# Optimization experiments

Measured on AMD Instinct MI355X. Metric: run time of the kernel, lower is better.

## Reference

```python
import math
import jax, jax.numpy as jnp
from jax import lax
import numpy as np

D_MODEL = 1024
BATCH = 2
SEQ = 8192
DEPTH = 2

HEAD_DIM = 64
N_MIX_HEADS = D_MODEL // HEAD_DIM
MIX_WIDTH = N_MIX_HEADS * HEAD_DIM
FOX_HEADS = N_MIX_HEADS // 4
NSA_HEADS = N_MIX_HEADS // 2
DIFF_HEADS = N_MIX_HEADS - FOX_HEADS - NSA_HEADS
FOX_W = FOX_HEADS * HEAD_DIM
NSA_W = NSA_HEADS * HEAD_DIM
DIFF_QK_DIM = HEAD_DIM // 2
DIFF_V_DIM = HEAD_DIM
DIFF_W = DIFF_HEADS * DIFF_V_DIM
NSA_KV_GROUPS = 2
NSA_HPG = NSA_HEADS // NSA_KV_GROUPS
NSA_KV_W = NSA_KV_GROUPS * HEAD_DIM
CMP_LEN = 32
CMP_STRIDE = 16
CMP_HIDDEN = 2 * HEAD_DIM
SEL_BLOCK = 64
SEL_TOPK = 16
WINDOW = 512
Q_BLOCK = 128
ROPE_THETA = 10000.0
LN_EPS = 1e-5
RMS_EPS = 1e-5
NEG_INF = -1e30
FORCE_SCORE = 1e30
DEEPNORM_ALPHA = (2 * DEPTH) ** 0.25
DEEPNORM_BETA = (8 * DEPTH) ** -0.25

SPLITS = (
    ('fox_q', FOX_W, False), ('fox_k', FOX_W, False), ('fox_v', FOX_W, True),
    ('fox_f', FOX_HEADS, False), ('fox_z', FOX_W, False),
    ('nsa_q', NSA_W, False),
    ('nsa_k_cmp', NSA_KV_W, False), ('nsa_v_cmp', NSA_KV_W, True),
    ('nsa_k_sel', NSA_KV_W, False), ('nsa_v_sel', NSA_KV_W, True),
    ('nsa_k_win', NSA_KV_W, False), ('nsa_v_win', NSA_KV_W, True),
    ('nsa_gate', 3 * NSA_HEADS, False), ('nsa_z', NSA_W, False),
    ('diff_q', DIFF_HEADS * 2 * DIFF_QK_DIM, False), ('diff_k', DIFF_HEADS * 2 * DIFF_QK_DIM, False),
    ('diff_v', DIFF_W, True), ('diff_z', DIFF_W, False),
)
IN_WIDTH = sum(w for _, w, _ in SPLITS)


def split_columns(proj):
    offsets, acc = [], 0
    for _, w, _ in SPLITS[:-1]:
        acc += w
        offsets.append(acc)
    parts = jnp.split(proj, offsets, axis=-1)
    return {name: part for (name, _, _), part in zip(SPLITS, parts)}


def masked_softmax(logits, mask):
    logits = jnp.where(mask, logits.astype(jnp.float32), NEG_INF)
    return jax.nn.softmax(logits, axis=-1) * mask


def rope(x):
    S, d = x.shape[1], x.shape[-1]
    half = d // 2
    inv = ROPE_THETA ** (-(jnp.arange(half, dtype=jnp.float32) * 2.0 / d))
    ang = jnp.arange(S, dtype=jnp.float32)[:, None] * inv[None, :]
    shape = (1, S) + (1,) * (x.ndim - 3) + (half,)
    cos, sin = jnp.cos(ang).reshape(shape), jnp.sin(ang).reshape(shape)
    x1 = x[..., :half].astype(jnp.float32)
    x2 = x[..., half:].astype(jnp.float32)
    return jnp.concatenate([x1 * cos - x2 * sin, x2 * cos + x1 * sin], axis=-1).astype(x.dtype)


def layer_norm(x, g, b):
    xf = x.astype(jnp.float32)
    mu = jnp.mean(xf, axis=-1, keepdims=True)
    var = jnp.mean(jnp.square(xf - mu), axis=-1, keepdims=True)
    return ((xf - mu) * lax.rsqrt(var + LN_EPS) * g + b).astype(x.dtype)


def rms_norm(x, g):
    xf = x.astype(jnp.float32)
    return (xf * lax.rsqrt(jnp.mean(jnp.square(xf), axis=-1, keepdims=True) + RMS_EPS) * g).astype(x.dtype)


def fox_attention(q, k, v, log_f):
    B, H, S, dk = q.shape
    c = jnp.cumsum(log_f, axis=-1)
    scale = dk ** -0.5
    key_pos = jnp.arange(S)

    def block(i):
        s0 = i * Q_BLOCK
        t = s0 + jnp.arange(Q_BLOCK)
        qb = lax.dynamic_slice_in_dim(q, s0, Q_BLOCK, axis=2)
        cq = lax.dynamic_slice_in_dim(c, s0, Q_BLOCK, axis=2)
        logits = (jnp.einsum('bhqd,bhkd->bhqk', qb, k).astype(jnp.float32) * scale
                  + cq[..., None] - c[:, :, None, :])
        p = masked_softmax(logits, key_pos[None, :] <= t[:, None]).astype(v.dtype)
        return jnp.einsum('bhqk,bhkd->bhqd', p, v)

    out = lax.map(block, jnp.arange(S // Q_BLOCK))
    return out.transpose(1, 0, 3, 2, 4).reshape(B, S, H * dk)


def diff_attention(q, k, v, lam):
    B, H, _, S, dq = q.shape
    scale = dq ** -0.5
    key_pos = jnp.arange(S)

    def block(i):
        s0 = i * Q_BLOCK
        t = s0 + jnp.arange(Q_BLOCK)
        qb = lax.dynamic_slice_in_dim(q, s0, Q_BLOCK, axis=3)
        logits = jnp.einsum('bhcqd,bhckd->bhcqk', qb, k).astype(jnp.float32) * scale
        p = masked_softmax(logits, key_pos[None, :] <= t[:, None])
        a = (p[:, :, 0] - lam * p[:, :, 1]).astype(v.dtype)
        return jnp.einsum('bhqk,bhkd->bhqd', a, v)

    out = lax.map(block, jnp.arange(S // Q_BLOCK))
    return out.transpose(1, 0, 3, 2, 4).reshape(B, S, H, v.shape[-1])


def compress(tok, pos_emb, w1, w2):
    B, S, G, dk = tok.shape
    n_cmp = (S - CMP_LEN) // CMP_STRIDE + 1
    idx = CMP_STRIDE * jnp.arange(n_cmp)[:, None] + jnp.arange(CMP_LEN)[None, :]
    blocks = tok[:, idx] + pos_emb[None, None, :, None, :]
    blocks = blocks.transpose(0, 3, 1, 2, 4).reshape(B, G, n_cmp, CMP_LEN * dk)
    return jax.nn.silu(blocks @ w1) @ w2


def gather_blocks(blocks, idx):
    return jax.vmap(jax.vmap(lambda blk, ix: blk[ix]))(blocks, idx)


def nsa_attention(q, k_cmp, v_cmp, k_sel, v_sel, k_win, v_win, gates,
                  pos_k, pos_v, w1_k, w2_k, w1_v, w2_v):
    B, S, H, dk = q.shape
    G, hpg = NSA_KV_GROUPS, NSA_HPG
    scale = dk ** -0.5
    qg = q.reshape(B, S, G, hpg, dk).transpose(0, 2, 3, 1, 4)
    gg = gates.reshape(B, S, G, hpg, 3).transpose(0, 2, 3, 1, 4)
    kc = compress(k_cmp, pos_k, w1_k, w2_k)
    vc = compress(v_cmp, pos_v, w1_v, w2_v)
    n_cmp = kc.shape[2]
    cmp_start = CMP_STRIDE * jnp.arange(n_cmp)
    cmp_end = cmp_start + CMP_LEN - 1
    n_slc = S // SEL_BLOCK
    n_sel = min(SEL_TOPK, n_slc)
    ksb = k_sel.reshape(B, n_slc, SEL_BLOCK, G, dk).transpose(0, 3, 1, 2, 4)
    vsb = v_sel.reshape(B, n_slc, SEL_BLOCK, G, dk).transpose(0, 3, 1, 2, 4)
    sel_start = SEL_BLOCK * jnp.arange(n_slc)
    overlap = (jnp.clip(jnp.minimum(cmp_start[:, None] + CMP_LEN, sel_start[None, :] + SEL_BLOCK)
                        - jnp.maximum(cmp_start[:, None], sel_start[None, :]), 0)
               .astype(jnp.float32) / CMP_LEN)
    j = jnp.arange(n_slc)
    pad = ((0, 0), (0, 0), (WINDOW, 0), (0, 0))
    kwp = jnp.pad(k_win.transpose(0, 2, 1, 3), pad)
    vwp = jnp.pad(v_win.transpose(0, 2, 1, 3), pad)

    def block(i):
        s0 = i * Q_BLOCK
        t = s0 + jnp.arange(Q_BLOCK)
        qb = lax.dynamic_slice_in_dim(qg, s0, Q_BLOCK, axis=3)
        gb = lax.dynamic_slice_in_dim(gg, s0, Q_BLOCK, axis=3)
        s_c = jnp.einsum('bghqd,bgnd->bghqn', qb, kc).astype(jnp.float32) * scale
        p_c = masked_softmax(s_c, cmp_end[None, :] <= t[:, None])
        o_c = jnp.einsum('bghqn,bgnd->bghqd', p_c.astype(vc.dtype), vc)
        imp = jnp.einsum('bghqn,nj->bgqj', p_c, overlap)
        cur = t // SEL_BLOCK
        valid = j[None, :] * SEL_BLOCK <= t[:, None]
        forced = (j[None, :] == 0) | (j[None, :] == cur[:, None]) | (j[None, :] == cur[:, None] - 1)
        score = jnp.where(valid, jnp.where(forced, FORCE_SCORE, imp), NEG_INF)
        _, idx = lax.top_k(score, n_sel)
        ks = gather_blocks(ksb, idx)
        vs = gather_blocks(vsb, idx)
        tok_pos = idx[..., None] * SEL_BLOCK + jnp.arange(SEL_BLOCK)
        m_s = (tok_pos <= t[None, None, :, None, None]).reshape(B, G, 1, Q_BLOCK, n_sel * SEL_BLOCK)
        s_s = (jnp.einsum('bghqd,bgqnld->bghqnl', qb, ks).astype(jnp.float32)
               .reshape(B, G, hpg, Q_BLOCK, n_sel * SEL_BLOCK) * scale)
        p_s = masked_softmax(s_s, m_s)
        o_s = jnp.einsum('bghqm,bgqmd->bghqd', p_s.astype(vs.dtype),
                         vs.reshape(B, G, Q_BLOCK, n_sel * SEL_BLOCK, dk))
        kw = lax.dynamic_slice_in_dim(kwp, s0, Q_BLOCK + WINDOW, axis=2)
        vw = lax.dynamic_slice_in_dim(vwp, s0, Q_BLOCK + WINDOW, axis=2)
        kpos = s0 - WINDOW + jnp.arange(Q_BLOCK + WINDOW)
        m_w = ((kpos[None, :] <= t[:, None]) & (t[:, None] - kpos[None, :] < WINDOW)
               & (kpos[None, :] >= 0))
        s_w = jnp.einsum('bghqd,bgkd->bghqk', qb, kw).astype(jnp.float32) * scale
        p_w = masked_softmax(s_w, m_w)
        o_w = jnp.einsum('bghqk,bgkd->bghqd', p_w.astype(vw.dtype), vw)
        return gb[..., 0:1] * o_c + gb[..., 1:2] * o_s + gb[..., 2:3] * o_w

    out = lax.map(block, jnp.arange(S // Q_BLOCK))
    return out.transpose(1, 0, 4, 2, 3, 5).reshape(B, S, H * dk)


def setup_inputs(seed: int = 0) -> dict:
    key = jax.random.key(seed)
    ks = jax.random.split(key, 20)
    nrm = lambda k, shape: jax.random.normal(k, shape, jnp.float32)
    col_scale = np.concatenate([np.full((w,), DEEPNORM_BETA if is_v else 1.0, np.float32)
                                for _, w, is_v in SPLITS])
    x = nrm(ks[0], (BATCH, SEQ, D_MODEL))
    w_in = nrm(ks[1], (DEPTH, D_MODEL, IN_WIDTH)) * (D_MODEL ** -0.5) * jnp.asarray(col_scale)
    b_fox_f = 4.0 + 0.1 * nrm(ks[2], (DEPTH, FOX_HEADS))
    cmp_pos_k = 0.1 * nrm(ks[3], (DEPTH, CMP_LEN, HEAD_DIM))
    cmp_pos_v = 0.1 * nrm(ks[4], (DEPTH, CMP_LEN, HEAD_DIM))
    cmp_w1_k = nrm(ks[5], (DEPTH, CMP_LEN * HEAD_DIM, CMP_HIDDEN)) * (CMP_LEN * HEAD_DIM) ** -0.5
    cmp_w2_k = nrm(ks[6], (DEPTH, CMP_HIDDEN, HEAD_DIM)) * CMP_HIDDEN ** -0.5
    cmp_w1_v = nrm(ks[7], (DEPTH, CMP_LEN * HEAD_DIM, CMP_HIDDEN)) * (CMP_LEN * HEAD_DIM) ** -0.5
    cmp_w2_v = nrm(ks[8], (DEPTH, CMP_HIDDEN, HEAD_DIM)) * CMP_HIDDEN ** -0.5
    lam_q1 = 0.1 * nrm(ks[9], (DEPTH, DIFF_QK_DIM))
    lam_k1 = 0.1 * nrm(ks[10], (DEPTH, DIFF_QK_DIM))
    lam_q2 = 0.1 * nrm(ks[11], (DEPTH, DIFF_QK_DIM))
    lam_k2 = 0.1 * nrm(ks[12], (DEPTH, DIFF_QK_DIM))
    diff_subln_g = 1.0 + 0.02 * nrm(ks[13], (DEPTH, DIFF_V_DIM))
    w_out = nrm(ks[14], (DEPTH, MIX_WIDTH, D_MODEL)) * (MIX_WIDTH ** -0.5) * DEEPNORM_BETA
    ln_g = 1.0 + 0.02 * nrm(ks[15], (DEPTH, D_MODEL))
    ln_b = 0.02 * nrm(ks[16], (DEPTH, D_MODEL))
# ... rest of the reference not shown
```

## Files before the change

### kernel.hip

```cpp
#include <hip/hip_runtime.h>
#include <hip/hip_cooperative_groups.h>
#include <stdint.h>
#include <cstdio>
namespace cg = cooperative_groups;

#ifndef COOP
#define COOP 1
#endif
#ifndef REPEAT
#define REPEAT 0
#endif

#define DI __device__ __forceinline__
typedef unsigned short bf16_t;
typedef short bf16x8 __attribute__((ext_vector_type(8)));
typedef short s16x4 __attribute__((ext_vector_type(4)));
typedef float f32x16 __attribute__((ext_vector_type(16)));
typedef float f32x4 __attribute__((ext_vector_type(4)));
typedef float f32x2 __attribute__((ext_vector_type(2)));
typedef unsigned u32x4 __attribute__((ext_vector_type(4)));
typedef unsigned u32x2 __attribute__((ext_vector_type(2)));
typedef __bf16 bf16x2_t __attribute__((ext_vector_type(2)));

#define MFMA32(a, b, c) __builtin_amdgcn_mfma_f32_32x32x16_bf16((a), (b), (c), 0, 0, 0)

constexpr int BATCH = 2, SEQ = 8192, DMODEL = 1024, MTOK = BATCH * SEQ, NIN = 3868, NPAD = 3968, DEPTH = 2;
constexpr float LOG2E = 1.4426950408889634f;
constexpr float NEGBIG = -1e30f;
constexpr float MINIT = -1e20f;
constexpr int NTHREADS = 256;

constexpr size_t MiB = 1u << 20;
constexpr size_t OFF_CTR = 0, OFF_LAM = 4096, OFF_B1 = 8192, OFF_BAR = 16384, CTL_ZERO_BYTES = 32768;
constexpr size_t OFF_ROPE64 = 1 * MiB, OFF_ROPE32 = 3 * MiB, OFF_WIN = 4 * MiB, OFF_WOUT = 20 * MiB, OFF_W1T = 24 * MiB;
constexpr size_t OFF_XB = 26 * MiB, OFF_G = 58 * MiB, OFF_MIX = 90 * MiB;
constexpr size_t OFF_QF = 122 * MiB, OFF_KF = 130 * MiB, OFF_VFT = 138 * MiB, OFF_QN = 146 * MiB;
constexpr size_t OFF_KCT = 162 * MiB, OFF_VCT = 166 * MiB, OFF_KS = 170 * MiB, OFF_VST = 174 * MiB, OFF_KW = 178 * MiB, OFF_VWT = 182 * MiB;
constexpr size_t OFF_QD = 186 * MiB, OFF_KD = 194 * MiB, OFF_VDT = 202 * MiB;
constexpr size_t OFF_LOGF = 210 * MiB, OFF_CUM = 210 * MiB + 256 * 1024, OFF_GATES = 211 * MiB;
constexpr size_t OFF_KC = 213 * MiB, OFF_VCC = 213 * MiB + 256 * 1024, WS_NEED = 214 * MiB;

constexpr int LDS_BYTES = 73728;
constexpr int ATT_BUF = 18944, ATT_V = 9216, ATT_C = 18432;
constexpr int LDS_IMP = 3 * ATT_BUF, LDS_SEL = LDS_BYTES - 512;
static_assert(LDS_IMP + 16384 <= LDS_SEL, "LDS map");
constexpr int GEMM_AB = 18432;

struct Params {
  const float *x, *w_in, *b_fox_f, *pos_k, *pos_v, *w1_k, *w2_k, *w1_v, *w2_v, *lq1, *lk1, *lq2, *lk2, *subln_g, *w_out, *ln_g, *ln_b;
  float* out;
  char* ws;
  long pad_;
};

DI unsigned short f2bf(float f) { unsigned u = __float_as_uint(f); return (unsigned short)((u + 0x7fffu + ((u >> 16) & 1u)) >> 16); }
DI unsigned pk2(float lo, float hi) { f32x2 v = {lo, hi}; bf16x2_t b = __builtin_convertvector(v, bf16x2_t); return __builtin_bit_cast(unsigned, b); }
DI float silu(float x) { return x / (1.f + __expf(-x)); }
DI float sigmoidf(float x) { return 1.f / (1.f + __expf(-x)); }
DI float ex2(float x) { return __builtin_amdgcn_exp2f(x); }
DI float xhalf_max(float v) { auto rr = __builtin_amdgcn_permlane32_swap(__float_as_uint(v), __float_as_uint(v), false, false); return fmaxf(__uint_as_float(rr[0]), __uint_as_float(rr[1])); }
DI float xhalf_sum(float v) { auto rr = __builtin_amdgcn_permlane32_swap(__float_as_uint(v), __float_as_uint(v), false, false); return __uint_as_float(rr[0]) + __uint_as_float(rr[1]); }
DI int crow(int i, int h) { return (i & 3) + 8 * (i >> 2) + 4 * h; }

DI int get_tid() { int t = threadIdx.x; asm volatile("" : "+v"(t)); return t; }
DI int orig_col(int n) {
  int s = n >> 6, c = n & 63;
  if (s < 4) return s * 64 + c;
  if (s < 8) return 256 + (s - 4) * 64 + c;
  if (s < 12) return 512 + (s - 8) * 64 + c;
  if (s < 16) return 772 + (s - 12) * 64 + c;
  if (s < 24) return 1028 + (s - 16) * 64 + c;
  if (s < 36) return 1540 + (s - 24) * 64 + c;
  if (s < 44) return 2332 + (s - 36) * 64 + c;
  if (s < 52) { int base = 2844 + (s - 44) * 64; int nt = c >> 5, r = c & 31, comp = r >> 4, i = r & 15; return base + comp * 32 + nt * 16 + i; }
  if (s < 60) return 3356 + (s - 52) * 64 + c;
  if (s == 60) { if (c < 4) return 768 + c; if (c < 28) return 2308 + (c - 4); return -1; }
  return -1;
}

DI void p0_prologue(const Params& P) {
  const long gtid = (long)blockIdx.x * NTHREADS + get_tid(), gsz = (long)gridDim.x * NTHREADS;
  char* ws = P.ws;
  if (gtid < DEPTH) {
    int l = (int)gtid; float a = 0.f, b = 0.f;
    for (int i = 0; i < 32; ++i) { a += P.lq1[l * 32 + i] * P.lk1[l * 32 + i]; b += P.lq2[l * 32 + i] * P.lk2[l * 32 + i]; }
    float lam_init = 0.8f - 0.6f * expf(-0.3f * (float)l);
    ((float*)(ws + OFF_LAM))[l] = expf(a) - expf(b) + lam_init;
    ((float*)(ws + OFF_LAM))[2 + l] = lam_init;
  }
  for (long it = gtid; it < DEPTH * 2 * 128; it += gsz) {
    int j = it & 127, kv = (it >> 7) & 1, l = (int)(it >> 8);
    const float* pos = (kv ? P.pos_v : P.pos_k) + (size_t)l * 2048;
    const float* w1 = (kv ? P.w1_v : P.w1_k) + (size_t)l * 2048 * 128;
    float a = 0.f;
    for (int k = 0; k < 2048; ++k) a += pos[k] * w1[(size_t)k * 128 + j];
    ((float*)(ws + OFF_B1))[it] = a;
  }
  for (long it = gtid; it < (long)SEQ * 48; it += gsz) {
    int s = (int)(it / 48), i = (int)(it % 48);
    float inv; f32x2* dst;
    if (i < 32) { inv = powf(10000.f, -((float)i * 2.0f / 64.f)); dst = (f32x2*)(ws + OFF_ROPE64) + (size_t)s * 32 + i; }
    else { int ii = i - 32; inv = powf(10000.f, -((float)ii * 2.0f / 32.f)); dst = (f32x2*)(ws + OFF_ROPE32) + (size_t)s * 16 + ii; }
    float ang = (float)s * inv;
    double t = (double)ang * 0.15915494309189535; double fr = t - floor(t); float f = (float)fr;
    f32x2 cs = {__builtin_amdgcn_cosf(f), __builtin_amdgcn_sinf(f)};
    *dst = cs;
  }
  for (long it = gtid; it < (long)DEPTH * 128 * NPAD; it += gsz) {
    int n = (int)(it % NPAD); int k8 = (int)((it / NPAD) & 127); int l = (int)(it / ((long)NPAD * 128));
    int oc = orig_col(n);
    u32x4 v = {0u, 0u, 0u, 0u};
    if (oc >= 0) { const float* src = P.w_in + (size_t)l * DMODEL * NIN + (size_t)(k8 * 8) * NIN + oc;
      float f[8];
#pragma unroll
      for (int j = 0; j < 8; ++j) f[j] = src[(size_t)j * NIN];
      v.x = pk2(f[0], f[1]); v.y = pk2(f[2], f[3]); v.z = pk2(f[4], f[5]); v.w = pk2(f[6], f[7]); }
    *(u32x4*)((bf16_t*)(ws + OFF_WIN) + ((size_t)l * NPAD + n) * DMODEL + k8 * 8) = v;
  }
  for (long it = gtid; it < (long)DEPTH * 128 * 1024; it += gsz) {
    int n = (int)(it & 1023); int k8 = (int)((it >> 10) & 127); int l = (int)(it >> 17);
    const float* src = P.w_out + (size_t)l * 1024 * 1024 + (size_t)(k8 * 8) * 1024 + n;
    float f[8];
#pragma unroll
    for (int j = 0; j < 8; ++j) f[j] = src[(size_t)j * 1024];
    u32x4 v; v.x = pk2(f[0], f[1]); v.y = pk2(f[2], f[3]); v.z = pk2(f[4], f[5]); v.w = pk2(f[6], f[7]);
    *(u32x4*)((bf16_t*)(ws + OFF_WOUT) + ((size_t)l * 1024 + n) * 1024 + k8 * 8) = v;
  }
  for (long it = gtid; it < (long)DEPTH * 2 * 256 * 128; it += gsz) {
    int j = (int)(it & 127); int k8 = (int)((it >> 7) & 255); int kv = (int)((it >> 15) & 1); int l = (int)(it >> 16);
    const float* src = (kv ? P.w1_v : P.w1_k) + (size_t)l * 2048 * 128 + (size_t)(k8 * 8) * 128 + j;
    float f[8];
#pragma unroll
    for (int jj = 0; jj < 8; ++jj) f[jj] = src[(size_t)jj * 128];
    u32x4 v; v.x = pk2(f[0], f[1]); v.y = pk2(f[2], f[3]); v.z = pk2(f[4], f[5]); v.w = pk2(f[6], f[7]);
    *(u32x4*)((bf16_t*)(ws + OFF_W1T) + (((size_t)l * 2 + kv) * 128 + j) * 2048 + k8 * 8) = v;
  }
  for (long it = gtid; it < (long)MTOK * DMODEL / 8; it += gsz) {
    const f32x4* src = (const f32x4*)P.x + it * 2; f32x4 a = src[0], b = src[1];
    u32x4 v; v.x = pk2(a[0], a[1]); v.y = pk2(a[2], a[3]); v.z = pk2(b[0], b[1]); v.w = pk2(b[2], b[3]);
    *((u32x4*)(ws + OFF_XB) + it) = v;
  }
}

DI void gemm_mainloop(const bf16_t* A, long lda, int a_row_max, const bf16_t* Bt, long ldb, int K, char* lds, f32x16 (&acc)[2][2]) {
  const int tid = get_tid(), lane = tid & 63, wave = tid >> 6, wm = wave >> 1, wn = wave & 1, r = lane & 31, h = lane >> 5;
#pragma unroll
  for (int a = 0; a < 2; ++a)
#pragma unroll
    for (int b = 0; b < 2; ++b)
#pragma unroll
      for (int i = 0; i < 16; ++i) acc[a][b][i] = 0.f;
  u32x4 ra0[4], rb0[4], ra1[4], rb1[4];
  const bf16_t* ap[4]; const bf16_t* bp[4]; int ldso[4];
#pragma unroll
  for (int p = 0; p < 4; ++p) { int id = tid + 256 * p, row = id >> 3, ch = id & 7; int ar = row < a_row_max ? row : a_row_max;
    ap[p] = A + (long)ar * lda + ch * 8; bp[p] = Bt + (long)row * ldb + ch * 8; ldso[p] = row * 144 + ch * 16; }
  const int nk = K >> 6;
#pragma unroll
  for (int p = 0; p < 4; ++p) { ra0[p] = *(const u32x4*)(ap[p]); rb0[p] = *(const u32x4*)(bp[p]); }
#pragma unroll
  for (int p = 0; p < 4; ++p) { ra1[p] = *(const u32x4*)(ap[p] + 64); rb1[p] = *(const u32x4*)(bp[p] + 64); }
  __syncthreads();
  const char* pa = lds + (64 * wm + r) * 144 + 16 * h; const char* pb = lds + GEMM_AB + (64 * wn + r) * 144 + 16 * h;
#define GEMM_STEP(RA, RB, SLOT, KT) do { \
    char* bufA = lds + (SLOT) * (2 * GEMM_AB); char* bufB = bufA + GEMM_AB; \
    _Pragma("unroll") for (int p = 0; p < 4; ++p) { *(u32x4*)(bufA + ldso[p]) = RA[p]; *(u32x4*)(bufB + ldso[p]) = RB[p]; } \
    __syncthreads(); \
    if ((KT) + 2 < nk) { _Pragma("unroll") for (int p = 0; p < 4; ++p) { RA[p] = *(const u32x4*)(ap[p] + ((KT) + 2) * 64); RB[p] = *(const u32x4*)(bp[p] + ((KT) + 2) * 64); } } \
    _Pragma("unroll") for (int ks = 0; ks < 4; ++ks) { \
      const char* qa = pa + (SLOT) * (2 * GEMM_AB) + ks * 32; const char* qb = pb + (SLOT) * (2 * GEMM_AB) + ks * 32; \
      bf16x8 a0 = *(const bf16x8*)(qa), a1 = *(const bf16x8*)(qa + 32 * 144); \
      bf16x8 b0 = *(const bf16x8*)(qb), b1 = *(const bf16x8*)(qb + 32 * 144); \
      acc[0][0] = MFMA32(a0, b0, acc[0][0]); acc[0][1] = MFMA32(a0, b1, acc[0][1]); \
      acc[1][0] = MFMA32(a1, b0, acc[1][0]); acc[1][1] = MFMA32(a1, b1, acc[1][1]); } } while (0)
  for (int kt = 0; kt < nk; kt += 2) {
    GEMM_STEP(ra0, rb0, 0, kt);
    GEMM_STEP(ra1, rb1, 1, kt + 1);
  }
#undef GEMM_STEP
}

DI bool xcd_tile(int i, int NT, int& mt, int& nt) {
  const int G = gridDim.x;
  if ((G & 7) == 0 && G >= 8) {
    const int x = blockIdx.x & 7, j = blockIdx.x >> 3, per = G >> 3;
    const int u = j + per * i; if (u >= 16 * NT) return false;
    const int grp = u / (8 * NT), v = u - grp * (8 * NT);
    mt = 16 * x + 8 * grp + (v & 7); nt = v >> 3; return true;
  }
  const int t = blockIdx.x + G * i; if (t >= 128 * NT) return false;
  mt = t / NT; nt = t - mt * NT; return true;
}

DI void epi_inproj(const Params& P, int l, const f32x16 (&acc)[2][2], int m0, int n0) {
  const int tid = get_tid(), lane = tid & 63, wave = tid >> 6, wm = wave >> 1, wn = wave & 1, r = lane & 31, h = lane >> 5;
  char* ws = P.ws;
  const int slot = (n0 >> 6) + wn;
  const int b = m0 >> 13;
  const int srow0 = (m0 & (SEQ - 1)) + 64 * wm;
  int cat = 0;
  int rope = 0; float scale = 1.f; bf16_t* dst = nullptr; int gcol = 0;
  const float QS = 0.125f * LOG2E;
  if (slot < 4) { cat = 1; scale = QS; dst = (bf16_t*)(ws + OFF_QF) + (size_t)(b * 4 + slot) * SEQ * 64; }
  else if (slot < 8) { cat = 1; dst = (bf16_t*)(ws + OFF_KF) + (size_t)(b * 4 + slot - 4) * SEQ * 64; }
  else if (slot < 12) { cat = 2; dst = (bf16_t*)(ws + OFF_VFT) + (size_t)(b * 4 + slot - 8) * SEQ * 64; }
  else if (slot < 16) { cat = 3; gcol = (slot - 12) * 64; }
  else if (slot < 24) { cat = 1; rope = 1; scale = QS; dst = (bf16_t*)(ws + OFF_QN) + (size_t)(b * 8 + slot - 16) * SEQ * 64; }
  else if (slot < 26) { cat = 1; rope = 1; dst = (bf16_t*)(ws + OFF_KCT) + (size_t)(b * 2 + slot - 24) * SEQ * 64; }
  else if (slot < 28) { cat = 1; dst = (bf16_t*)(ws + OFF_VCT) + (size_t)(b * 2 + slot - 26) * SEQ * 64; }
  else if (slot < 30) { cat = 1; rope = 1; dst = (bf16_t*)(ws + OFF_KS) + (size_t)(b * 2 + slot - 28) * SEQ * 64; }
  else if (slot < 32) { cat = 2; dst = (bf16_t*)(ws + OFF_VST) + (size_t)(b * 2 + slot - 30) * SEQ * 64; }
  else if (slot < 34) { cat = 1; rope = 1; dst = (bf16_t*)(ws + OFF_KW) + (size_t)(b * 2 + slot - 32) * SEQ * 64; }
  else if (slot < 36) { cat = 2; dst = (bf16_t*)(ws + OFF_VWT) + (size_t)(b * 2 + slot - 34) * SEQ * 64; }
  else if (slot < 44) { cat = 3; gcol = 256 + (slot - 36) * 64; }
  else if (slot < 48) { cat = 1; rope = 2; scale = 0.17677669529663687f * LOG2E; dst = (bf16_t*)(ws + OFF_QD) + (size_t)(b * 4 + slot - 44) * SEQ * 64; }
  else if (slot < 52) { cat = 1; rope = 2; dst = (bf16_t*)(ws + OFF_KD) + (size_t)(b * 4 + slot - 48) * SEQ * 64; }
  else if (slot < 56) { cat = 2; dst = (bf16_t*)(ws + OFF_VDT) + (size_t)(b * 4 + slot - 52) * SEQ * 64; }
  else if (slot < 60) { cat = 3; gcol = 768 + (slot - 56) * 64; }
  else if (slot == 60) cat = 4;

  if (cat == 1) {
    int c0 = r, c1 = 32 + r;
    if (rope == 2) { int comp = r >> 4, ii = r & 15; c0 = comp * 32 + ii; c1 = comp * 32 + 16 + ii; }
    const f32x2* tab = (rope == 1) ? ((const f32x2*)(ws + OFF_ROPE64) + r) : ((const f32x2*)(ws + OFF_ROPE32) + (r & 15));
    const int tstride = (rope == 1) ? 32 : 16;
#pragma unroll
    for (int mt = 0; mt < 2; ++mt)
#pragma unroll
      for (int i = 0; i < 16; ++i) {
        int s = srow0 + 32 * mt + crow(i, h);
        float v0 = acc[mt][0][i], v1 = acc[mt][1][i];
        if (rope) { f32x2 cs = tab[(size_t)s * tstride]; float y0 = v0 * cs[0] - v1 * cs[1], y1 = v1 * cs[0] + v0 * cs[1]; v0 = y0; v1 = y1; }
        v0 *= scale; v1 *= scale;
        dst[(size_t)s * 64 + c0] = f2bf(v0); dst[(size_t)s * 64 + c1] = f2bf(v1);
      }
  } else if (cat == 2) {
#pragma unroll
    for (int mt = 0; mt < 2; ++mt)
#pragma unroll
      for (int g = 0; g < 4; ++g) {
        int s = srow0 + 32 * mt + 8 * g + 4 * h;
#pragma unroll
        for (int nt = 0; nt < 2; ++nt) {
          u32x2 v; v.x = pk2(acc[mt][nt][4 * g], acc[mt][nt][4 * g + 1]); v.y = pk2(acc[mt][nt][4 * g + 2], acc[mt][nt][4 * g + 3]);
          *(u32x2*)(dst + (size_t)(32 * nt + r) * SEQ + s) = v;
        }
      }
  } else if (cat == 3) {
    bf16_t* G = (bf16_t*)(ws + OFF_G);
#pragma unroll
    for (int mt = 0; mt < 2; ++mt)
#pragma unroll
      for (int i = 0; i < 16; ++i) {
        size_t row = (size_t)m0 + 64 * wm + 32 * mt + crow(i, h);
        G[row * 1024 + gcol + r] = f2bf(silu(acc[mt][0][i])); G[row * 1024 + gcol + 32 + r] = f2bf(silu(acc[mt][1][i]));
      }
  } else if (cat == 4) {
    if (r < 28) {
      float bias = (r < 4) ? P.b_fox_f[l * 4 + r] : 0.f;
#pragma unroll
      for (int mt = 0; mt < 2; ++mt)
#pragma unroll
        for (int i = 0; i < 16; ++i) {
          int s = srow0 + 32 * mt + crow(i, h);
          float v = acc[mt][0][i];
          if (r < 4) { float xx = v + bias; float ls = fminf(xx, 0.f) - log1pf(expf(-fabsf(xx)));
            ((float*)(ws + OFF_LOGF))[(size_t)(b * 4 + r) * SEQ + s] = ls * LOG2E; }
          else ((float*)(ws + OFF_GATES))[((size_t)b * SEQ + s) * 24 + (r - 4)] = sigmoidf(v);
        }
    }
  }
}

DI void p1_inproj(const Params& P, int l, char* lds) {
  const bf16_t* A = (const bf16_t*)(P.ws + OFF_XB);
  const bf16_t* Bt = (const bf16_t*)(P.ws + OFF_WIN) + (size_t)l * NPAD * DMODEL;
  const int NT = NPAD / 128;
  int mt, nt;
  for (int i = 0; xcd_tile(i, NT, mt, nt); ++i) {
    f32x16 acc[2][2];
    gemm_mainloop(A + (size_t)mt * 128 * DMODEL, DMODEL, 127, Bt + (size_t)nt * 128 * DMODEL, DMODEL, DMODEL, lds, acc);
    epi_inproj(P, l, acc, mt * 128, nt * 128);
  }
}

DI void p4_outproj(const Params& P, int l, char* lds) {
  const bf16_t* A = (const bf16_t*)(P.ws + OFF_MIX);
  const bf16_t* Bt = (const bf16_t*)(P.ws + OFF_WOUT) + (size_t)l * 1024 * 1024;
  const float* xres = (l == 0) ? P.x : P.out;
  const float alpha = 1.4142135623730951f;
  const int tid = get_tid(), lane = tid & 63, wave = tid >> 6, wm = wave >> 1, wn = wave & 1, r = lane & 31, h = lane >> 5;
  int mt, nt;
  for (int i = 0; xcd_tile(i, 8, mt, nt); ++i) {
    f32x16 acc[2][2];
    gemm_mainloop(A + (size_t)mt * 128 * 1024, 1024, 127, Bt + (size_t)nt * 128 * 1024, 1024, 1024, lds, acc);
#pragma unroll
    for (int a = 0; a < 2; ++a)
#pragma unroll
      for (int bb = 0; bb < 2; ++bb)
#pragma unroll
        for (int i = 0; i < 16; ++i) {
          size_t row = (size_t)mt * 128 + 64 * wm + 32 * a + crow(i, h); int col = nt * 128 + 64 * wn + 32 * bb + r;
          P.out[row * 1024 + col] = alpha * xres[row * 1024 + col] + acc[a][bb][i];
        }
  }
}

DI void p5_ln(const Params& P, int l) {
  const int lane = get_tid() & 63, wave = get_tid() >> 6;
  const float* g = P.ln_g + l * 1024; const float* bb = P.ln_b + l * 1024;
  for (int row = blockIdx.x * 4 + wave; row < MTOK; row += gridDim.x * 4) {
    float* p = P.out + (size_t)row * 1024;
    f32x4 v[4]; float s = 0.f;
#pragma unroll
    for (int k = 0; k < 4; ++k) { v[k] = *(const f32x4*)(p + k * 256 + lane * 4); s += v[k][0] + v[k][1] + v[k][2] + v[k][3]; }
#pragma unroll
    for (int o = 32; o >= 1; o >>= 1) s += __shfl_xor(s, o);
    float mean = s * (1.f / 1024.f); float q = 0.f;
#pragma unroll
    for (int k = 0; k < 4; ++k)
#pragma unroll
      for (int e = 0; e < 4; ++e) { float d = v[k][e] - mean; q += d * d; }
#pragma unroll
    for (int o = 32; o >= 1; o >>= 1) q += __shfl_xor(q, o);
    float rstd = rsqrtf(q * (1.f / 1024.f) + 1e-5f);
#pragma unroll
    for (int k = 0; k < 4; ++k) {
      int c = k * 256 + lane * 4; f32x4 gg = *(const f32x4*)(g + c), bv = *(const f32x4*)(bb + c); f32x4 o;
#pragma unroll
      for (int e = 0; e < 4; ++e) o[e] = (v[k][e] - mean) * rstd * gg[e] + bv[e];
      *(f32x4*)(p + c) = o;
      if (l + 1 < DEPTH) {
// ... 258 lines not shown
  {
    const float m_fin = st.m, inv_l = st_invl(st);
    st_init(st);
    run_tiles<M_CMP2>(st, qf, src, 0, ntc, tq, twmax, 7, 0, nullptr, m_fin, inv_l, imp + ql, lds, tid, r, h);
  }
  __syncthreads();
  {
    const int q = tid >> 3, jg = tid & 7; const int t = t0 + q, cur = t >> 6;
    unsigned key[16];
#pragma unroll
    for (int e = 0; e < 16; ++e) { int j = 16 * jg + e; unsigned v = imp[j * 32 + q];
      bool valid = j <= cur, forced = (j == 0) || (j == cur) || (j == cur - 1);
      key[e] = !valid ? 0u : (forced ? (0xFFFFFF80u | (unsigned)(127 - j)) : ((v << 7) | (unsigned)(127 - j))); }
    unsigned sel = 0;
    for (int round = 0; round < 16; ++round) {
      unsigned m = key[0];
#pragma unroll
      for (int e = 1; e < 16; ++e) m = m > key[e] ? m : key[e];
      unsigned o;
      o = __shfl_xor(m, 1); m = m > o ? m : o; o = __shfl_xor(m, 2); m = m > o ? m : o; o = __shfl_xor(m, 4); m = m > o ? m : o;
      if (m != 0u) {
#pragma unroll
        for (int e = 0; e < 16; ++e) if (key[e] == m) { sel |= 1u << e; key[e] = 0u; }
      }
    }
    ((unsigned short*)selm)[q * 8 + jg] = (unsigned short)sel;
  }
  __syncthreads();
#pragma unroll
  for (int i = 0; i < 8; ++i) { stash[i * 64] = pk2(gc * st.o[0][2 * i], gc * st.o[0][2 * i + 1]); stash[(8 + i) * 64] = pk2(gc * st.o[1][2 * i], gc * st.o[1][2 * i + 1]); }
  src.K = (const bf16_t*)(P.ws + OFF_KS) + (size_t)bg * SEQ * 64; src.Vt = (const bf16_t*)(P.ws + OFF_VST) + (size_t)bg * SEQ * 64; src.vstride = SEQ;
  st_init(st);
  run_tiles<M_SEL>(st, qf, src, 0, (tmax >> 6) + 1, tq, twmax, 7, 0, selm + ql * 4, 0.f, 0.f, nullptr, lds, tid, r, h);
  { const float inv = st_invl(st) * gs;
#pragma unroll
    for (int i = 0; i < 8; ++i) { unsigned a = stash[i * 64], bq = stash[(8 + i) * 64];
      stash[i * 64] = pk2(__uint_as_float(a << 16) + inv * st.o[0][2 * i], __uint_as_float(a & 0xffff0000u) + inv * st.o[0][2 * i + 1]);
      stash[(8 + i) * 64] = pk2(__uint_as_float(bq << 16) + inv * st.o[1][2 * i], __uint_as_float(bq & 0xffff0000u) + inv * st.o[1][2 * i + 1]); } }
  src.K = (const bf16_t*)(P.ws + OFF_KW) + (size_t)bg * SEQ * 64; src.Vt = (const bf16_t*)(P.ws + OFF_VWT) + (size_t)bg * SEQ * 64;
  st_init(st);
  { int lo_t = t0 - 511; int T0 = lo_t > 0 ? (lo_t >> 6) : 0;
    run_tiles<M_WIN>(st, qf, src, T0, (tmax >> 6) + 1, tq, twmax, 7, 0, nullptr, 0.f, 0.f, nullptr, lds, tid, r, h); }
  { const float inv = st_invl(st) * gw;
#pragma unroll
    for (int i = 0; i < 8; ++i) { unsigned a = stash[i * 64], bq = stash[(8 + i) * 64];
      st.o[0][2 * i] = __uint_as_float(a << 16) + inv * st.o[0][2 * i]; st.o[0][2 * i + 1] = __uint_as_float(a & 0xffff0000u) + inv * st.o[0][2 * i + 1];
      st.o[1][2 * i] = __uint_as_float(bq << 16) + inv * st.o[1][2 * i]; st.o[1][2 * i + 1] = __uint_as_float(bq & 0xffff0000u) + inv * st.o[1][2 * i + 1]; } }
  const size_t token = (size_t)b * SEQ + tq;
#pragma unroll
  for (int dt = 0; dt < 2; ++dt)
#pragma unroll
    for (int g = 0; g < 4; ++g)
      store_mix(P, token, 256 + head8 * 64 + 32 * dt + 8 * g + 4 * h, st.o[dt][4 * g], st.o[dt][4 * g + 1], st.o[dt][4 * g + 2], st.o[dt][4 * g + 3]);
}

DI void compress_tile(const Params& P, int l, int id, char* lds) {
  const int tid = get_tid(), lane = tid & 63, wave = tid >> 6, wm = wave >> 1, wn = wave & 1, r = lane & 31, h = lane >> 5;
  const int kv = id >> 4, bg = (id >> 2) & 3, mt = id & 3;
  const bf16_t* tok = (const bf16_t*)(P.ws + (kv ? OFF_VCT : OFF_KCT)) + (size_t)bg * SEQ * 64;
  const bf16_t* Bt = (const bf16_t*)(P.ws + OFF_W1T) + ((size_t)l * 2 + kv) * 128 * 2048;
  f32x16 acc[2][2];
  int rowmax = 510 - 128 * mt; if (rowmax > 127) rowmax = 127;
  gemm_mainloop(tok + (size_t)mt * 128 * 1024, 1024, rowmax, Bt, 2048, 2048, lds, acc);
  __syncthreads();
  float* H = (float*)lds;
  const float* bias = (const float*)(P.ws + OFF_B1) + (l * 2 + kv) * 128;
#pragma unroll
  for (int a = 0; a < 2; ++a)
#pragma unroll
    for (int bb = 0; bb < 2; ++bb) { int col = 64 * wn + 32 * bb + r; float bv = bias[col];
#pragma unroll
      for (int i = 0; i < 16; ++i) { int row = 64 * wm + 32 * a + crow(i, h); H[row * 129 + col] = silu(acc[a][bb][i] + bv); } }
  __syncthreads();
  const float* w2 = (kv ? P.w2_v : P.w2_k) + (size_t)l * 128 * 64;
  const int c = tid & 63, rg = tid >> 6;
  float o[32];
#pragma unroll
  for (int i = 0; i < 32; ++i) o[i] = 0.f;
  for (int j = 0; j < 128; ++j) { float w = w2[j * 64 + c];
#pragma unroll
    for (int i = 0; i < 32; ++i) o[i] += H[(rg * 32 + i) * 129 + j] * w; }
  if (kv == 0) { bf16_t* dst = (bf16_t*)(P.ws + OFF_KC) + (size_t)bg * 512 * 64;
#pragma unroll
    for (int i = 0; i < 32; ++i) { int n = 128 * mt + rg * 32 + i; dst[(size_t)n * 64 + c] = f2bf(o[i]); } }
  else { bf16_t* dst = (bf16_t*)(P.ws + OFF_VCC) + (size_t)bg * 64 * 512;
#pragma unroll
    for (int i = 0; i < 32; ++i) { int n = 128 * mt + rg * 32 + i; dst[(size_t)c * 512 + n] = f2bf(o[i]); } }
  __syncthreads();
}

DI void cumsum_seq(const Params& P, int bh, char* lds) {
  const int tid = get_tid();
  const float* src = (const float*)(P.ws + OFF_LOGF) + (size_t)bh * SEQ + tid * 32;
  float* dst = (float*)(P.ws + OFF_CUM) + (size_t)bh * SEQ + tid * 32;
  float* tot = (float*)lds;
  f32x4 v[8]; float s = 0.f;
#pragma unroll
  for (int k = 0; k < 8; ++k) { v[k] = *(const f32x4*)(src + 4 * k);
#pragma unroll
    for (int e = 0; e < 4; ++e) { s += v[k][e]; v[k][e] = s; } }
  __syncthreads();
  tot[tid] = s;
  __syncthreads();
  float base = 0.f;
  for (int i = 0; i < tid; ++i) base += tot[i];
#pragma unroll
  for (int k = 0; k < 8; ++k) { f32x4 o;
#pragma unroll
    for (int e = 0; e < 4; ++e) o[e] = v[k][e] + base;
    *(f32x4*)(dst + 4 * k) = o; }
  __syncthreads();
}

DI int next_unit(unsigned* ctr, int* s_unit) {
  __syncthreads();
  if (get_tid() == 0) *s_unit = (int)atomicAdd(ctr, 1u);
  __syncthreads();
  return *s_unit;
}

DI void p2_phase(const Params& P, int l, char* lds, int* s_unit, int rep = 0) {
  unsigned* ctr = (unsigned*)(P.ws + OFF_CTR) + (l * 4 + 0 + 16 * rep);
  for (;;) {
    int u = next_unit(ctr, s_unit);
    if (u >= 32 + 8 + 1024) break;
    if (u < 32) compress_tile(P, l, u, lds);
    else if (u < 40) cumsum_seq(P, u - 32, lds);
    else { int v = u - 40; diff_unit(P, l, v & 7, 127 - (v >> 3), lds); }
  }
}
DI void p3_phase(const Params& P, int l, char* lds, int* s_unit, int rep = 0) {
  unsigned* ctr = (unsigned*)(P.ws + OFF_CTR) + (l * 4 + 1 + 16 * rep);
  for (;;) {
    int u = next_unit(ctr, s_unit);
    if (u >= 512 + 1024) break;
#ifndef NO_FOX
    if (u < 512) fox_unit(P, u & 7, 63 - (u >> 3), lds);
#endif
#ifndef NO_NSA
    if (u >= 512) { int v = u - 512; nsa_unit(P, v & 3, 255 - (v >> 2), lds); }
#endif
  }
}

template <int KIND> DI void run_phase(const Params& P, int l, char* lds, int* s_unit, int rep = 0) {
  if constexpr (KIND == 0) p0_prologue(P);
  else if constexpr (KIND == 1) p1_inproj(P, l, lds);
  else if constexpr (KIND == 2) p2_phase(P, l, lds, s_unit, rep);
  else if constexpr (KIND == 3) p3_phase(P, l, lds, s_unit, rep);
  else if constexpr (KIND == 4) p4_outproj(P, l, lds);
  else p5_ln(P, l);
}
template <int KIND> __global__ void __launch_bounds__(NTHREADS, 2) phase_kernel(Params P, int l) {
  __shared__ __attribute__((aligned(16))) char lds[LDS_BYTES];
  __shared__ int s_unit;
  run_phase<KIND>(P, l, lds, &s_unit);
}
#if COOP
#define GSYNC() do { asm volatile("" ::: "memory"); cg::this_grid().sync(); asm volatile("" ::: "memory"); } while (0)
#define XB_TMO      128
#define XB_XCNT(j)  (256  + 64 * (j))
#define XB_XSUB(j)  (1280 + 64 * (j))
#define XB_XGEN(j)  (2304 + 64 * (j))
#define XB_TOP      3328
#define XB_TOPGEN   3392
#define XCD_BAR_WORDS 3456
#define XB_SPIN_CAP (1u << 22)
#define LAS __attribute__((address_space(3)))
DI unsigned xb_ld(unsigned* p) { return __hip_atomic_load(p, __ATOMIC_RELAXED, __HIP_MEMORY_SCOPE_AGENT); }
DI unsigned xb_add(unsigned* p, unsigned v) { return __hip_atomic_fetch_add(p, v, __ATOMIC_RELAXED, __HIP_MEMORY_SCOPE_AGENT); }
DI unsigned xb_xcc_id() { return (unsigned)__builtin_amdgcn_s_getreg((3 << 11) | 20) & 0xFu; }
#define XB_SPIN(cond, bar) do { unsigned _sp = 0; while (cond) { __builtin_amdgcn_s_sleep(1); \
    if ((++_sp & 255u) == 0u) { if (xb_ld(&(bar)[XB_TMO])) break; if (_sp > XB_SPIN_CAP) { atomicAdd(&(bar)[XB_TMO], 1u); break; } } } } while (0)
struct XcdBarrier { unsigned* bar; unsigned x; volatile LAS unsigned* st; };
DI XcdBarrier xcd_barrier_post(unsigned* bar, volatile LAS unsigned* st) {
  XcdBarrier b; b.bar = bar; b.x = xb_xcc_id(); b.st = st;
  if (threadIdx.x == 0) (void)xb_add(&bar[XB_XCNT(b.x)], 1u);
  return b;
}
DI void xcd_barrier_complete(unsigned* bar, unsigned x, unsigned& nloc, unsigned& nx) {
  const unsigned G = gridDim.x * gridDim.y * gridDim.z;
  unsigned sum, cnt, mine, sp = 0u;
  for (;;) {
    sum = 0u; cnt = 0u; mine = 0u;
#pragma unroll
    for (unsigned j = 0; j < 16; ++j) { const unsigned c = xb_ld(&bar[XB_XCNT(j)]); sum += c; cnt += (c > 0u) ? 1u : 0u; mine = (j == x) ? c : mine; }
    if (sum == G) break;
    __builtin_amdgcn_s_sleep(1);
    if ((++sp & 255u) == 0u) { if (xb_ld(&bar[XB_TMO])) break; if (sp > XB_SPIN_CAP) { atomicAdd(&bar[XB_TMO], 1u); break; } }
  }
  nloc = mine > 0u ? mine : 1u; nx = cnt > 0u ? cnt : 1u;
}
DI void xcd_barrier(const XcdBarrier& b) {
  asm volatile("s_waitcnt vmcnt(0)" ::: "memory");
  __syncthreads();
  if (threadIdx.x == 0) {
    unsigned* bar = b.bar;
    __builtin_amdgcn_s_waitcnt(0);
    unsigned nloc = b.st[0], nx = b.st[1];
    if (nloc == 0u) { xcd_barrier_complete(bar, b.x, nloc, nx); b.st[0] = nloc; b.st[1] = nx; }
    const unsigned old = xb_add(&bar[XB_XSUB(b.x)], 1u);
    const unsigned gen = old / nloc;
    if (old + 1u == (gen + 1u) * nloc) {
      __builtin_amdgcn_fence(__ATOMIC_RELEASE, "agent");
      asm volatile("s_waitcnt vmcnt(0)" ::: "memory");
      const unsigned og = xb_add(&bar[XB_TOP], 1u);
      const unsigned tg = og / nx;
      if (og + 1u == (tg + 1u) * nx) xb_add(&bar[XB_TOPGEN], 1u);
      else XB_SPIN(xb_ld(&bar[XB_TOPGEN]) == tg, bar);
      __builtin_amdgcn_fence(__ATOMIC_ACQUIRE, "agent");
      xb_add(&bar[XB_XGEN(b.x)], 1u);
      asm volatile("s_waitcnt vmcnt(0)" ::: "memory");
    } else {
      XB_SPIN(xb_ld(&bar[XB_XGEN(b.x)]) == gen, bar);
      __builtin_amdgcn_fence(__ATOMIC_ACQUIRE, "agent");
      asm volatile("s_waitcnt vmcnt(0)" ::: "memory");
    }
  }
  __syncthreads();
}
#ifndef CG_ALL
#define BSYNC() do { asm volatile("" ::: "memory"); xcd_barrier(xb); asm volatile("" ::: "memory"); } while (0)
#else
#define BSYNC() GSYNC()
#endif
__global__ void __launch_bounds__(NTHREADS, 2) fwd_kernel(Params P) {
  __shared__ __attribute__((aligned(16))) char lds[LDS_BYTES];
  __shared__ int s_unit;
  __shared__ uint4 xb_words;
  if (threadIdx.x == 0) xb_words = make_uint4(0u, 0u, 0u, 0u);
  __syncthreads();
  const XcdBarrier xb = xcd_barrier_post((unsigned*)(P.ws + OFF_BAR), (volatile LAS unsigned*)&xb_words);
  if (P.pad_ == 0x5eed) GSYNC();
  run_phase<0>(P, 0, lds, &s_unit); BSYNC();
  for (int l = 0; l < DEPTH; ++l) {
    run_phase<1>(P, l, lds, &s_unit); BSYNC();
#if REPEAT == 1
    run_phase<1>(P, l, lds, &s_unit, 1); BSYNC();
#endif
    run_phase<2>(P, l, lds, &s_unit); BSYNC();
#if REPEAT == 2
    run_phase<2>(P, l, lds, &s_unit, 1); BSYNC();
#endif
    run_phase<3>(P, l, lds, &s_unit); BSYNC();
#if REPEAT == 3
    run_phase<3>(P, l, lds, &s_unit, 1); BSYNC();
#endif
    run_phase<4>(P, l, lds, &s_unit); BSYNC();
    run_phase<5>(P, l, lds, &s_unit); if (l + 1 < DEPTH) BSYNC();
  }
}
#endif

extern "C" void kernel_launch(void* const* d_in, const int* in_sizes, int n_in, void* d_out, int out_size, void* d_ws, size_t ws_size, hipStream_t stream) {
  static int grid_blocks = 0;
  if (!grid_blocks) {
    int dev = 0, cus = 0, per_cu = 0;
    (void)hipGetDevice(&dev);
    (void)hipDeviceGetAttribute(&cus, hipDeviceAttributeMultiprocessorCount, dev);
#if COOP
    (void)hipOccupancyMaxActiveBlocksPerMultiprocessor(&per_cu, fwd_kernel, NTHREADS, 0);
#else
    per_cu = 2;
#endif
    if (per_cu < 1) per_cu = 1;
    if (per_cu > 2) per_cu = 2;
    if (cus < 1) cus = 256;
    grid_blocks = cus * per_cu;
  }
  if (n_in != 17 || ws_size < WS_NEED) { fprintf(stderr, "kernel_launch: unexpected inputs (%d) or workspace (%zu)\n", n_in, ws_size); return; }
  Params p{};
  p.x = (const float*)d_in[0]; p.w_in = (const float*)d_in[1]; p.b_fox_f = (const float*)d_in[2]; p.pos_k = (const float*)d_in[3]; p.pos_v = (const float*)d_in[4];
  p.w1_k = (const float*)d_in[5]; p.w2_k = (const float*)d_in[6]; p.w1_v = (const float*)d_in[7]; p.w2_v = (const float*)d_in[8];
  p.lq1 = (const float*)d_in[9]; p.lk1 = (const float*)d_in[10]; p.lq2 = (const float*)d_in[11]; p.lk2 = (const float*)d_in[12];
  p.subln_g = (const float*)d_in[13]; p.w_out = (const float*)d_in[14]; p.ln_g = (const float*)d_in[15]; p.ln_b = (const float*)d_in[16];
  p.out = (float*)d_out; p.ws = (char*)d_ws;
  (void)hipMemsetAsync((char*)d_ws + OFF_CTR, 0, 4096, stream);
  (void)hipMemsetAsync((char*)d_ws + OFF_BAR, 0, CTL_ZERO_BYTES - OFF_BAR, stream);
#if COOP
  void* args[] = {&p};
  hipError_t e = hipLaunchCooperativeKernel((void*)fwd_kernel, dim3(grid_blocks), dim3(NTHREADS), args, 0, stream);
  if (e != hipSuccess) fprintf(stderr, "cooperative launch failed: %s (grid %d)\n", hipGetErrorString(e), grid_blocks);
#else
  const dim3 g(grid_blocks), b(NTHREADS);
  hipLaunchKernelGGL(phase_kernel<0>, g, b, 0, stream, p, 0);
  for (int l = 0; l < DEPTH; ++l) {
    hipLaunchKernelGGL(phase_kernel<1>, g, b, 0, stream, p, l);
    hipLaunchKernelGGL(phase_kernel<2>, g, b, 0, stream, p, l);
    hipLaunchKernelGGL(phase_kernel<3>, g, b, 0, stream, p, l);
    hipLaunchKernelGGL(phase_kernel<4>, g, b, 0, stream, p, l);
    hipLaunchKernelGGL(phase_kernel<5>, g, b, 0, stream, p, l);
  }
#endif
}
```

Measured before the change: 2.196 ms.

## Stage GEMM tiles via direct global-to-LDS loads with XOR-swizzled layout

Replaces the register-staged GEMM mainloop (global load to VGPRs, then LDS store with padded 144-byte rows) with global_load_lds direct copies into an XOR-swizzled, unpadded 128-byte row layout, double-buffered one tile ahead. The aim is to cut VGPR pressure and LDS write instructions and to avoid bank conflicts without padding. The trade-off is that prefetch depth drops from two stages to one, and every k-step now waits on vmcnt(0) plus a barrier. Shared-memory control words are also folded into the main LDS array so total LDS use stays aligned.

```diff
diff --git a/kernel.hip b/kernel.hip
--- a/kernel.hip
+++ b/kernel.hip
@@ -40,7 +40,7 @@
 constexpr size_t OFF_LOGF = 210 * MiB, OFF_CUM = 210 * MiB + 256 * 1024, OFF_GATES = 211 * MiB;
 constexpr size_t OFF_KC = 213 * MiB, OFF_VCC = 213 * MiB + 256 * 1024, WS_NEED = 214 * MiB;
 
-constexpr int LDS_BYTES = 73728;
+constexpr int LDS_BYTES = 73728, LDS_CTL = 32;
 constexpr int ATT_BUF = 18944, ATT_V = 9216, ATT_C = 18432;
 constexpr int LDS_IMP = 3 * ATT_BUF, LDS_SEL = LDS_BYTES - 512;
 static_assert(LDS_IMP + 16384 <= LDS_SEL, "LDS map");
@@ -142,42 +142,47 @@
   }
 }
 
+#define LDSAS __attribute__((address_space(3)))
+DI void glds16(const char* gsrc, char* ldst) {
+  __builtin_amdgcn_global_load_lds((const unsigned*)gsrc, (LDSAS unsigned*)ldst, 16, 0, 0);
+}
 DI void gemm_mainloop(const bf16_t* A, long lda, int a_row_max, const bf16_t* Bt, long ldb, int K, char* lds, f32x16 (&acc)[2][2]) {
-  const int tid = get_tid(), lane = tid & 63, wave = tid >> 6, wm = wave >> 1, wn = wave & 1, r = lane & 31, h = lane >> 5;
+  const int tid = get_tid(), lane = tid & 63, wave = __builtin_amdgcn_readfirstlane(tid >> 6), wm = wave >> 1, wn = wave & 1, r = lane & 31, h = lane >> 5;
 #pragma unroll
   for (int a = 0; a < 2; ++a)
 #pragma unroll
     for (int b = 0; b < 2; ++b)
 #pragma unroll
       for (int i = 0; i < 16; ++i) acc[a][b][i] = 0.f;
-  u32x4 ra0[4], rb0[4], ra1[4], rb1[4];
-  const bf16_t* ap[4]; const bf16_t* bp[4]; int ldso[4];
-#pragma unroll
-  for (int p = 0; p < 4; ++p) { int id = tid + 256 * p, row = id >> 3, ch = id & 7; int ar = row < a_row_max ? row : a_row_max;
-    ap[p] = A + (long)ar * lda + ch * 8; bp[p] = Bt + (long)row * ldb + ch * 8; ldso[p] = row * 144 + ch * 16; }
+  const char* ga[4]; const char* gb[4];
+#pragma unroll
+  for (int i = 0; i < 4; ++i) { const int row = 32 * wave + 8 * i + (lane >> 3), ch = (lane & 7) ^ ((row >> 1) & 7); const int ar = row < a_row_max ? row : a_row_max;
+    ga[i] = (const char*)(A + (long)ar * lda) + ch * 16; gb[i] = (const char*)(Bt + (long)row * ldb) + ch * 16; }
+  char* const ldw = lds + (32 * wave) * 128;
   const int nk = K >> 6;
-#pragma unroll
-  for (int p = 0; p < 4; ++p) { ra0[p] = *(const u32x4*)(ap[p]); rb0[p] = *(const u32x4*)(bp[p]); }
-#pragma unroll
-  for (int p = 0; p < 4; ++p) { ra1[p] = *(const u32x4*)(ap[p] + 64); rb1[p] = *(const u32x4*)(bp[p] + 64); }
-  __syncthreads();
-  const char* pa = lds + (64 * wm + r) * 144 + 16 * h; const char* pb = lds + GEMM_AB + (64 * wn + r) * 144 + 16 * h;
-#define GEMM_STEP(RA, RB, SLOT, KT) do { \
-    char* bufA = lds + (SLOT) * (2 * GEMM_AB); char* bufB = bufA + GEMM_AB; \
-    _Pragma("unroll") for (int p = 0; p < 4; ++p) { *(u32x4*)(bufA + ldso[p]) = RA[p]; *(u32x4*)(bufB + ldso[p]) = RB[p]; } \
-    __syncthreads(); \
-    if ((KT) + 2 < nk) { _Pragma("unroll") for (int p = 0; p < 4; ++p) { RA[p] = *(const u32x4*)(ap[p] + ((KT) + 2) * 64); RB[p] = *(const u32x4*)(bp[p] + ((KT) + 2) * 64); } } \
-    _Pragma("unroll") for (int ks = 0; ks < 4; ++ks) { \
-      const char* qa = pa + (SLOT) * (2 * GEMM_AB) + ks * 32; const char* qb = pb + (SLOT) * (2 * GEMM_AB) + ks * 32; \
-      bf16x8 a0 = *(const bf16x8*)(qa), a1 = *(const bf16x8*)(qa + 32 * 144); \
-      bf16x8 b0 = *(const bf16x8*)(qb), b1 = *(const bf16x8*)(qb + 32 * 144); \
-      acc[0][0] = MFMA32(a0, b0, acc[0][0]); acc[0][1] = MFMA32(a0, b1, acc[0][1]); \
-      acc[1][0] = MFMA32(a1, b0, acc[1][0]); acc[1][1] = MFMA32(a1, b1, acc[1][1]); } } while (0)
-  for (int kt = 0; kt < nk; kt += 2) {
-    GEMM_STEP(ra0, rb0, 0, kt);
-    GEMM_STEP(ra1, rb1, 1, kt + 1);
-  }
-#undef GEMM_STEP
+#define GEMM_STAGE(BUF, KT) do { _Pragma("unroll") for (int i = 0; i < 4; ++i) { \
+    glds16(ga[i] + (long)(KT) * 128, ldw + (BUF) * 32768 + i * 1024); glds16(gb[i] + (long)(KT) * 128, ldw + (BUF) * 32768 + 16384 + i * 1024); } } while (0)
+  __syncthreads();
+  GEMM_STAGE(0, 0);
+  asm volatile("s_waitcnt vmcnt(0)" ::: "memory");
+  __syncthreads();
+  const int sw = (r >> 1) & 7;
+  const char* pa = lds + (64 * wm + r) * 128; const char* pb = lds + 16384 + (64 * wn + r) * 128;
+  for (int kt = 0; kt < nk; ++kt) {
+    const int cur = kt & 1;
+    if (kt + 1 < nk) GEMM_STAGE(cur ^ 1, kt + 1);
+#pragma unroll
+    for (int ks = 0; ks < 4; ++ks) {
+      const int x = ((2 * ks + h) ^ sw) * 16 + cur * 32768;
+      bf16x8 a0 = *(const bf16x8*)(pa + x), a1 = *(const bf16x8*)(pa + x + 32 * 128);
+      bf16x8 b0 = *(const bf16x8*)(pb + x), b1 = *(const bf16x8*)(pb + x + 32 * 128);
+      acc[0][0] = MFMA32(a0, b0, acc[0][0]); acc[0][1] = MFMA32(a0, b1, acc[0][1]);
+      acc[1][0] = MFMA32(a1, b0, acc[1][0]); acc[1][1] = MFMA32(a1, b1, acc[1][1]);
+    }
+    asm volatile("s_waitcnt vmcnt(0)" ::: "memory");
+    __syncthreads();
+  }
+#undef GEMM_STAGE
 }
 
 DI bool xcd_tile(int i, int NT, int& mt, int& nt) {
@@ -742,9 +747,8 @@
   else p5_ln(P, l);
 }
 template <int KIND> __global__ void __launch_bounds__(NTHREADS, 2) phase_kernel(Params P, int l) {
-  __shared__ __attribute__((aligned(16))) char lds[LDS_BYTES];
-  __shared__ int s_unit;
-  run_phase<KIND>(P, l, lds, &s_unit);
+  __shared__ __attribute__((aligned(16))) char lds[LDS_BYTES + LDS_CTL];
+  run_phase<KIND>(P, l, lds, (int*)(lds + LDS_BYTES));
 }
 #if COOP
 #define GSYNC() do { asm volatile("" ::: "memory"); cg::this_grid().sync(); asm volatile("" ::: "memory"); } while (0)
@@ -815,29 +819,28 @@
 #define BSYNC() GSYNC()
 #endif
 __global__ void __launch_bounds__(NTHREADS, 2) fwd_kernel(Params P) {
-  __shared__ __attribute__((aligned(16))) char lds[LDS_BYTES];
-  __shared__ int s_unit;
-  __shared__ uint4 xb_words;
-  if (threadIdx.x == 0) xb_words = make_uint4(0u, 0u, 0u, 0u);
-  __syncthreads();
-  const XcdBarrier xb = xcd_barrier_post((unsigned*)(P.ws + OFF_BAR), (volatile LAS unsigned*)&xb_words);
+  __shared__ __attribute__((aligned(16))) char lds[LDS_BYTES + LDS_CTL];
+  int* const s_unit_p = (int*)(lds + LDS_BYTES);
+  if (threadIdx.x == 0) *(uint4*)(lds + LDS_BYTES + 16) = make_uint4(0u, 0u, 0u, 0u);
+  __syncthreads();
+  const XcdBarrier xb = xcd_barrier_post((unsigned*)(P.ws + OFF_BAR), (volatile LAS unsigned*)(lds + LDS_BYTES + 16));
   if (P.pad_ == 0x5eed) GSYNC();
-  run_phase<0>(P, 0, lds, &s_unit); BSYNC();
+  run_phase<0>(P, 0, lds, s_unit_p); BSYNC();
   for (int l = 0; l < DEPTH; ++l) {
-    run_phase<1>(P, l, lds, &s_unit); BSYNC();
+    run_phase<1>(P, l, lds, s_unit_p); BSYNC();
 #if REPEAT == 1
-    run_phase<1>(P, l, lds, &s_unit, 1); BSYNC();
-#endif
-    run_phase<2>(P, l, lds, &s_unit); BSYNC();
+    run_phase<1>(P, l, lds, s_unit_p, 1); BSYNC();
+#endif
+    run_phase<2>(P, l, lds, s_unit_p); BSYNC();
 #if REPEAT == 2
-    run_phase<2>(P, l, lds, &s_unit, 1); BSYNC();
-#endif
-    run_phase<3>(P, l, lds, &s_unit); BSYNC();
+    run_phase<2>(P, l, lds, s_unit_p, 1); BSYNC();
+#endif
+    run_phase<3>(P, l, lds, s_unit_p); BSYNC();
 #if REPEAT == 3
-    run_phase<3>(P, l, lds, &s_unit, 1); BSYNC();
-#endif
-    run_phase<4>(P, l, lds, &s_unit); BSYNC();
-    run_phase<5>(P, l, lds, &s_unit); if (l + 1 < DEPTH) BSYNC();
+    run_phase<3>(P, l, lds, s_unit_p, 1); BSYNC();
+#endif
+    run_phase<4>(P, l, lds, s_unit_p); BSYNC();
+    run_phase<5>(P, l, lds, s_unit_p); if (l + 1 < DEPTH) BSYNC();
   }
 }
 #endif
```

Measured after the change: 2.133 ms. 1.03x faster.
